# Optimization experiments

Hardware: AMD Instinct MI355X
Metric: run time of the kernel (lower is better)

The kernel has to match this reference:

```python
import math
import jax, jax.numpy as jnp
from jax import lax

D_MODEL = 1024
BATCH = 32
SEQ = 256
DEPTH = 2
DEC_BATCH = 8
DEC_SEQ = 1024
PAST_LEN = 512

GRID_W = 64
NA_HEADS = 8
HEAD_DIM = 64
NA_WIDTH = NA_HEADS * HEAD_DIM
NA_MAX_ROWS = 8
NA_COLS = 16
NA_BAND = 2 * NA_COLS
S5_GROUPS = 16
S5_GROUP_CH = 16
S5_WIDTH = S5_GROUPS * S5_GROUP_CH
S5_STATE = 64
LRU_WIDTH = 256
LRU_BLOCKS = 4
LRU_BLOCK = LRU_WIDTH // LRU_BLOCKS
LRU_C = 8.0
LRU_CONV = 4
FFN_DIM = 2816
FFN_CONV = 3
ATTN_BLOCK = 128
N_BRANCH = 3
IN_SPLITS = (NA_WIDTH, 2 * NA_WIDTH, 3 * NA_WIDTH, 3 * NA_WIDTH + S5_WIDTH,
             3 * NA_WIDTH + S5_WIDTH + LRU_WIDTH, 3 * NA_WIDTH + S5_WIDTH + 2 * LRU_WIDTH)
IN_WIDTH = 3 * NA_WIDTH + S5_WIDTH + 2 * LRU_WIDTH + N_BRANCH * D_MODEL
EPS = 1e-6
NEG_INF = -1e30


def rms_norm(x, g):
    x32 = x.astype(jnp.float32)
    y = x32 * lax.rsqrt(jnp.mean(x32 * x32, axis=-1, keepdims=True) + EPS)
    return y.astype(x.dtype) * g


def dw_conv(x, w, b, pad_left, pad_right):
    ch = x.shape[-1]
    y = lax.conv_general_dilated(x, w[:, None, :].astype(x.dtype), window_strides=(1,),
                                 padding=[(pad_left, pad_right)],
                                 dimension_numbers=('NWC', 'WIO', 'NWC'), feature_group_count=ch)
    return y + b


def linear_scan(a, b, h0, reverse):
    if reverse:
        a, b = jnp.flip(a, axis=1), jnp.flip(b, axis=1)

    def combine(left, right):
        a1, b1 = left
        a2, b2 = right
        return a1 * a2, a2 * b1 + b2

    a_cum, h_cum = lax.associative_scan(combine, (a, b), axis=1)
    h = h_cum + a_cum * h0[:, None]
    h_last = h[:, -1]
    if reverse:
        h = jnp.flip(h, axis=1)
    return h, h_last


def context_attention(q, k, v):
    bsz, length, heads, dh = q.shape
    nb = length // ATTN_BLOCK
    qb = (q * HEAD_DIM ** -0.5).reshape(bsz, nb, ATTN_BLOCK, heads, dh).swapaxes(0, 1)

    def block(qi):
        s = jnp.einsum('bqhd,bkhd->bhqk', qi, k).astype(jnp.float32)
        p = jax.nn.softmax(s, axis=-1).astype(v.dtype)
        return jnp.einsum('bhqk,bkhd->bqhd', p, v)

    out = lax.map(block, qb)
    return out.swapaxes(0, 1).reshape(bsz, length, heads * dh)


def neighbourhood_attention(q, k, v, k_ctx, v_ctx, rpb):
    bsz, length, heads, dh = q.shape
    rows = length // GRID_W
    wr = min(NA_MAX_ROWS, rows)
    ncb = GRID_W // NA_COLS
    r = jnp.arange(rows)
    row_idx = jnp.clip(r - wr // 2, 0, rows - wr)[:, None] + jnp.arange(wr)
    band0 = jnp.clip(jnp.arange(ncb) * NA_COLS - NA_COLS // 2, 0, GRID_W - NA_BAND)
    col_idx = band0[:, None] + jnp.arange(NA_BAND)
    qcol = jnp.arange(GRID_W).reshape(ncb, NA_COLS)
    win0 = jnp.clip(qcol - NA_COLS // 2, 0, GRID_W - NA_COLS)
    kc = col_idx[:, None, :]
    in_win = (kc >= win0[..., None]) & (kc < win0[..., None] + NA_COLS)
    dy = row_idx - r[:, None] + NA_MAX_ROWS - 1
    dx = jnp.clip(kc - qcol[..., None] + NA_COLS - 1, 0, 2 * NA_COLS - 2)
    bias = rpb[:, dy[:, None, None, :, None], dx[None, :, :, None, :]].astype(jnp.float32)

    k_grid = k.reshape(bsz, rows, GRID_W, heads, dh)
    v_grid = v.reshape(bsz, rows, GRID_W, heads, dh)
    gi_r = row_idx[:, :, None, None]
    gi_c = col_idx[None, None]
    kg = k_grid[:, gi_r, gi_c]
    vg = v_grid[:, gi_r, gi_c]
    qg = (q * HEAD_DIM ** -0.5).reshape(bsz, rows, ncb, NA_COLS, heads, dh)

    s_loc = jnp.einsum('brjqhd,brwjkhd->bhrjqwk', qg, kg).astype(jnp.float32) + bias
    s_loc = jnp.where(in_win[:, :, None, :], s_loc, NEG_INF)
    s_ctx = jnp.einsum('brjqhd,bchd->bhrjqc', qg, k_ctx).astype(jnp.float32)
    n_loc = wr * NA_BAND
    s = jnp.concatenate([s_loc.reshape(bsz, heads, rows, ncb, NA_COLS, n_loc), s_ctx], axis=-1)
    p = jax.nn.softmax(s, axis=-1).astype(v.dtype)
    p_loc = p[..., :n_loc].reshape(bsz, heads, rows, ncb, NA_COLS, wr, NA_BAND)
    out = (jnp.einsum('bhrjqwk,brwjkhd->brjqhd', p_loc, vg)
           + jnp.einsum('bhrjqc,bchd->brjqhd', p[..., n_loc:], v_ctx))
    return out.reshape(bsz, length, heads * dh)


def s5_mixer(u, lp, h0):
    bsz, length, _ = u.shape
    f32 = jnp.float32
    u32 = u.astype(f32).reshape(bsz, length, S5_GROUPS, S5_GROUP_CH)
    lam = lax.complex(lp['s5_lam_re'].astype(f32), lp['s5_lam_im'].astype(f32))
    step = jnp.exp(lp['s5_log_step'].astype(f32))[..., None]
    lam_bar = jnp.exp(lam * step)
    b_mat = lax.complex(lp['s5_b_re'].astype(f32), lp['s5_b_im'].astype(f32))
    b_bar = ((lam_bar - 1.0) / lam)[..., None] * b_mat[None]
    c_mat = lax.complex(lp['s5_c_re'].astype(f32), lp['s5_c_im'].astype(f32))
    bu = jnp.einsum('blgp,dgnp->dblgn', u32.astype(jnp.complex64), b_bar)
    y = lp['s5_d'].astype(f32).reshape(S5_GROUPS, S5_GROUP_CH) * u32
    finals = []
    for d, reverse in enumerate((False, True)):
        a = jnp.broadcast_to(lam_bar[d], bu[d].shape)
        h, h_last = linear_scan(a, bu[d], h0[:, d], reverse)
        y = y + jnp.einsum('blgn,gpn->blgp', h, c_mat[d]).real
        finals.append(h_last)
    y = jax.nn.gelu(y.reshape(bsz, length, S5_WIDTH))
    y = y * jax.nn.sigmoid(y @ lp['s5_w_glu'].astype(f32))
    return y.astype(u.dtype), jnp.stack(finals, axis=1)


def rglru_mixer(xr, gate, lp, h0):
    bsz, length, _ = xr.shape
    f32 = jnp.float32
    pad_l = LRU_CONV // 2
    xc = dw_conv(xr, lp['lru_conv_w'], lp['lru_conv_b'], pad_l, LRU_CONV - 1 - pad_l).astype(f32)
    xb = xc.reshape(bsz, length, LRU_BLOCKS, LRU_BLOCK)

    def block_diag_gate(w, b):
        y = jnp.einsum('blhi,dhij->dblhj', xb, w.astype(f32)).reshape(2, bsz, length, LRU_WIDTH)
        return jax.nn.sigmoid(y + b.astype(f32)[:, None, None, :])

    r = block_diag_gate(lp['lru_w_a'], lp['lru_b_a'])
    i = block_diag_gate(lp['lru_w_x'], lp['lru_b_x'])
    log_a = -LRU_C * r * jax.nn.softplus(-lp['lru_lam'].astype(f32))[:, None, None, :]
    a = jnp.exp(log_a)
    b = jnp.sqrt(-jnp.expm1(2.0 * log_a)) * (i * xc[None])
    h_f, last_f = linear_scan(a[0], b[0], h0[:, 0].astype(f32), False)
    h_b, last_b = linear_scan(a[1], b[1], h0[:, 1].astype(f32), True)
    y = (h_f + h_b) * jax.nn.gelu(gate.astype(f32))
    return y.astype(xr.dtype), jnp.stack([last_f, last_b], axis=1)


def token_mixer(h, lp, prefix):
    bsz, length, _ = h.shape
    z = h @ lp['w_in']
    q, k, v, u, xr, xg, g = jnp.split(z, IN_SPLITS, axis=-1)
    heads = (bsz, length, NA_HEADS, HEAD_DIM)
    q, k, v = q.reshape(heads), k.reshape(heads), v.reshape(heads)
    if prefix is None:
        attn = context_attention(q, k, v)
        s5_h0 = jnp.zeros((bsz, 2, S5_GROUPS, S5_STATE), jnp.complex64)
        lru_h0 = jnp.zeros((bsz, 2, LRU_WIDTH), jnp.float32)
    else:
        k_ctx, v_ctx, s5_h0, lru_h0 = prefix
        attn = neighbourhood_attention(q, k, v, k_ctx, v_ctx, lp['rpb'])
    s5_y, s5_last = s5_mixer(u, lp, s5_h0)
    lru_y, lru_last = rglru_mixer(xr, xg, lp, lru_h0)
    gates = jax.nn.sigmoid(g.reshape(bsz, length, N_BRANCH, D_MODEL).astype(jnp.float32)).astype(h.dtype)
    merged = (gates[:, :, 0] * (attn @ lp['w_br_attn'])
              + gates[:, :, 1] * (s5_y @ lp['w_br_s5'])
              + gates[:, :, 2] * (lru_y @ lp['w_br_lru']))
    return merged @ lp['w_out'], (k, v, s5_last, lru_last)


def conv_ffn(h, lp):
    a, b = jnp.split(h @ lp['ffn_w_up'], 2, axis=-1)
    a = dw_conv(a, lp['ffn_conv_w'], lp['ffn_conv_b'], FFN_CONV // 2, FFN_CONV - 1 - FFN_CONV // 2)
    return (jax.nn.gelu(a) * b) @ lp['ffn_w_down']


def layer(x, cond, lp, prefix):
    mod = jax.nn.silu(cond) @ lp['w_ada'] + lp['b_ada']
    sh1, sc1, gt1, sh2, sc2, gt2 = jnp.split(mod[:, None, :], 6, axis=-1)
    h = rms_norm(x, lp['g1']) * (1 + sc1) + sh1
    m, ctx_state = token_mixer(h, lp, prefix)
    x = x + gt1 * m
    h = rms_norm(x, lp['g2']) * (1 + sc2) + sh2
    x = x + gt2 * conv_ffn(h, lp)
    return x, ctx_state


def setup_inputs(seed: int = 0) -> dict:
    key = jax.random.key(seed)
    keys = iter(jax.random.split(key, 64))
    f32 = jnp.float32

    def nrm(shape, scale=1.0):
        return scale * jax.random.normal(next(keys), shape, f32)

    def unif(shape, lo, hi):
        return jax.random.uniform(next(keys), shape, f32, lo, hi)

    L = DEPTH
    n_idx = jnp.arange(S5_STATE, dtype=f32)
    lru_s = unif((L, 2, LRU_WIDTH), 0.9, 0.999) ** (1.0 / LRU_C)
    return {
        'x_prompt': nrm((BATCH, SEQ, D_MODEL)),
        'x_sample': nrm((DEC_BATCH, DEC_SEQ, D_MODEL)),
        'cache_k': nrm((DEC_BATCH, L, PAST_LEN, NA_HEADS, HEAD_DIM)),
        'cache_v': nrm((DEC_BATCH, L, PAST_LEN, NA_HEADS, HEAD_DIM)),
        'state_s5_re': nrm((DEC_BATCH, L, 2, S5_GROUPS, S5_STATE), 0.1),
        'state_s5_im': nrm((DEC_BATCH, L, 2, S5_GROUPS, S5_STATE), 0.1),
        'state_lru': nrm((DEC_BATCH, L, 2, LRU_WIDTH), 0.5),
        'c': nrm((DEC_BATCH, D_MODEL)),
        'c_ctx': nrm((D_MODEL,)),
        'w_ada': nrm((L, D_MODEL, 6 * D_MODEL), 0.5 * D_MODEL ** -0.5),
        'b_ada': nrm((L, 6 * D_MODEL), 0.01),
        'g_norm1': 1.0 + nrm((L, D_MODEL), 0.01),
        'g_norm2': 1.0 + nrm((L, D_MODEL), 0.01),
        'w_in': nrm((L, D_MODEL, IN_WIDTH), D_MODEL ** -0.5),
        'rpb': nrm((L, NA_HEADS, 2 * NA_MAX_ROWS - 1, 2 * NA_COLS - 1), 0.1),
        's5_lam_re': -0.5 + nrm((L, 2, S5_GROUPS, S5_STATE), 0.01),
        's5_lam_im': math.pi * n_idx + nrm((L, 2, S5_GROUPS, S5_STATE), 0.01),
        's5_log_step': jnp.log(unif((L, 2, S5_GROUPS), 0.001, 0.1)),
        's5_b_re': nrm((L, S5_GROUPS, S5_STATE, S5_GROUP_CH), (2 * S5_GROUP_CH) ** -0.5),
        's5_b_im': nrm((L, S5_GROUPS, S5_STATE, S5_GROUP_CH), (2 * S5_GROUP_CH) ** -0.5),
        's5_c_re': nrm((L, 2, S5_GROUPS, S5_GROUP_CH, S5_STATE), S5_STATE ** -0.5),
        's5_c_im': nrm((L, 2, S5_GROUPS, S5_GROUP_CH, S5_STATE), S5_STATE ** -0.5),
        's5_d': nrm((L, S5_WIDTH)),
# ... rest of the reference not shown
```

## Files before the change

kernel.hip:

```cpp
#include <hip/hip_runtime.h>
#include <hip/hip_cooperative_groups.h>
#include <stdint.h>
#include <cstdio>
namespace cg = cooperative_groups;

#define LAS __attribute__((address_space(3)))
typedef unsigned short bf16_t;
typedef short bf16x8 __attribute__((ext_vector_type(8)));
typedef float f32x4 __attribute__((ext_vector_type(4)));

struct Params {
  const float *x_prompt, *x_sample, *cache_k, *cache_v, *st_s5_re, *st_s5_im, *st_lru, *c, *c_ctx;
  const float *w_ada, *b_ada, *g1, *g2, *w_in, *rpb;
  const float *s5_lam_re, *s5_lam_im, *s5_log_step, *s5_b_re, *s5_b_im, *s5_c_re, *s5_c_im, *s5_d, *s5_w_glu;
  const float *lru_conv_w, *lru_conv_b, *lru_w_a, *lru_b_a, *lru_w_x, *lru_b_x, *lru_lam;
  const float *w_br_attn, *w_br_s5, *w_br_lru, *w_out, *ffn_w_up, *ffn_conv_w, *ffn_conv_b, *ffn_w_down, *g_final;
  float* out;
  char* ws;
};

#define OUT_NEWK 16777216
#define OUT_NEWV 25165824
#define OUT_S5RE 33554432
#define OUT_S5IM 33685504
// ... 610 lines not shown
#define S5_HS 136
#define S5_WAVE_BYTES 12800

__global__ void __launch_bounds__(512, 2) mega(Params p) {
  cg::grid_group grid = cg::this_grid();
  extern __shared__ __attribute__((aligned(16))) unsigned char dyn_lds[];
  LAS unsigned char* lds = (LAS unsigned char*)dyn_lds;
  char* smem_raw = (char*)dyn_lds;
  const int tid = threadIdx.x;
  const int lane = tid & 63, wave = tid >> 6;
  const int l15 = lane & 15, quad = lane >> 4;

  volatile LAS unsigned* xb_st = (volatile LAS unsigned*)(lds + 132096);
  if (tid == 0) { xb_st[0] = 0u; xb_st[1] = 0u; }
  __syncthreads();
  unsigned* const BAR = (unsigned*)(p.ws + WS_BAR);
  const XcdBarrier xb = xcd_barrier_post(BAR, xb_st);

  char* const WSB = p.ws;
  float* const OUTB = p.out;
#define X OUTB
#define MODALL ((float*)(WSB + WS_MOD))
#define WT ((bf16_t*)(WSB + WS_WT))
#define HBUF ((bf16_t*)(WSB + WS_HBUF))
#define UB (WSB + WS_UB)
#define QB ((bf16_t*)(WSB + WS_UB + UB_QB))
#define KB ((bf16_t*)(WSB + WS_UB + UB_KB))
#define VTC ((bf16_t*)(WSB + WS_UB + UB_VTC))
#define VTL ((bf16_t*)(WSB + WS_UB + UB_VTL))
#define U ((bf16_t*)(WSB + WS_UB + UB_U))
#define XR ((bf16_t*)(WSB + WS_UB + UB_XR))
#define XG ((bf16_t*)(WSB + WS_UB + UB_XG))
#define S5Y ((bf16_t*)(WSB + WS_UB + UB_S5Y))
#define LRUY ((bf16_t*)(WSB + WS_UB + UB_LRUY))
#define MG ((bf16_t*)(WSB + WS_UB + UB_MG))
#define KC ((bf16_t*)(WSB + WS_UB + UB_KC))
#define VCT ((bf16_t*)(WSB + WS_UB + UB_VCT))
#define G8 ((unsigned char*)(WSB + WS_UB + UB_G8))

  {
    float* sc = (float*)smem_raw;
    float* red = sc + 9 * 1024;
    if (blockIdx.x < 384) {
      for (int i = tid; i < 9 * 1024; i += 512) {
        int m = i >> 10, k = i & 1023;
        float v = (m == 0) ? p.c_ctx[k] : p.c[(m - 1) * 1024 + k];
        sc[i] = v / (1.f + __expf(-v));
      }
      __syncthreads();
      for (int item = blockIdx.x; item < 384; item += gridDim.x) {
        int l = item / 192, n0 = (item % 192) * 32;
        int cs_ = tid & 31, ks = tid >> 5;
        float a0 = 0, a1 = 0, a2 = 0, a3 = 0, a4 = 0, a5 = 0, a6 = 0, a7 = 0, a8 = 0;
        const float* w = p.w_ada + (size_t)l * 1024 * 6144 + (size_t)(ks * 64) * 6144 + n0 + cs_;
        const float* s0 = sc + ks * 64;
#pragma unroll 8
        for (int k = 0; k < 64; ++k) {
          float wv = __builtin_nontemporal_load(w + (size_t)k * 6144);
          a0 += s0[k] * wv; a1 += s0[1024 + k] * wv; a2 += s0[2048 + k] * wv; a3 += s0[3072 + k] * wv;
          a4 += s0[4096 + k] * wv; a5 += s0[5120 + k] * wv; a6 += s0[6144 + k] * wv; a7 += s0[7168 + k] * wv;
          a8 += s0[8192 + k] * wv;
        }
        red[(ks * 9 + 0) * 32 + cs_] = a0; red[(ks * 9 + 1) * 32 + cs_] = a1; red[(ks * 9 + 2) * 32 + cs_] = a2;
        red[(ks * 9 + 3) * 32 + cs_] = a3; red[(ks * 9 + 4) * 32 + cs_] = a4; red[(ks * 9 + 5) * 32 + cs_] = a5;
        red[(ks * 9 + 6) * 32 + cs_] = a6; red[(ks * 9 + 7) * 32 + cs_] = a7; red[(ks * 9 + 8) * 32 + cs_] = a8;
        __syncthreads();
        if (tid < 288) {
          int m = tid >> 5, c = tid & 31;
          float s = 0.f;
#pragma unroll
          for (int k2 = 0; k2 < 16; ++k2) s += red[(k2 * 9 + m) * 32 + c];
          MODALL[(size_t)(l * 9 + m) * 6144 + n0 + c] = s + p.b_ada[l * 6144 + n0 + c];
        }
        __syncthreads();
      }
    }
    __syncthreads();
    PH(11) convert_layer(p, 0, (float*)smem_raw, tid);
  }
  grid.sync();

  for (int l = 0; l < 2; ++l) {
    const float* MOD = MODALL + (size_t)l * 9 * 6144;
    if (l == 1) PH(11) convert_layer(p, 1, (float*)smem_raw, tid);
    PH(12) norm_phase(p, l, 0, l == 0, tid);
    GSYNC();

    float* const OUTP = p.out;
    PH(1) run_gemm(lds, HBUF, 1024, WT + WT_IN, 1024, 5120, 1024, [=](int row, int col, f32x4 v) {
      if (col < 512) {
        const float qs = 0.125f * 1.4426950408889634f;
        uint2 o; o.x = pack2(v[0] * qs, v[1] * qs); o.y = pack2(v[2] * qs, v[3] * qs);
        *(uint2*)(QB + (size_t)row * 512 + col) = o;
      } else if (col < 1024) {
        uint2 o; o.x = pack2(v[0], v[1]); o.y = pack2(v[2], v[3]);
        *(uint2*)(KB + (size_t)row * 512 + col - 512) = o;
        if (row < 8192) {
          int b = row >> 8, t = row & 255;
          *(f32x4*)(OUTP + OUT_NEWK + ((size_t)((b * 2 + l) * 256 + t)) * 512 + (col - 512)) = v;
        }
      } else if (col < 1536) {
        int c = col - 1024, h = c >> 6, d = c & 63;
        if (row < 8192) {
          int b = row >> 8, t = row & 255;
          bf16_t* vp = VTC + ((size_t)((b * 8 + h) * 64 + d)) * 256 + t;
          vp[0] = f2bf(v[0]); vp[256] = f2bf(v[1]); vp[512] = f2bf(v[2]); vp[768] = f2bf(v[3]);
          *(f32x4*)(OUTP + OUT_NEWV + ((size_t)((b * 2 + l) * 256 + t)) * 512 + c) = v;
        } else {
          int b = (row - 8192) >> 10, t = (row - 8192) & 1023;
          bf16_t* vp = VTL + ((size_t)((b * 8 + h) * 64 + d)) * 1024 + t;
          vp[0] = f2bf(v[0]); vp[1024] = f2bf(v[1]); vp[2048] = f2bf(v[2]); vp[3072] = f2bf(v[3]);
        }
      } else if (col < 2048) {
        uint2 o; o.x = pack2(v[0], v[1]); o.y = pack2(v[2], v[3]);
        bf16_t* dst = col < 1792 ? U + (size_t)row * 256 + (col - 1536) : XR + (size_t)row * 256 + (col - 1792);
        *(uint2*)dst = o;
      } else {
        uint32_t q0 = (uint32_t)(sigmoidf_(v[0]) * 255.f + 0.5f), q1 = (uint32_t)(sigmoidf_(v[1]) * 255.f + 0.5f);
        uint32_t q2 = (uint32_t)(sigmoidf_(v[2]) * 255.f + 0.5f), q3 = (uint32_t)(sigmoidf_(v[3]) * 255.f + 0.5f);
        *(uint32_t*)(G8 + (size_t)row * 3072 + (col - 2048)) = q0 | (q1 << 8) | (q2 << 16) | (q3 << 24);
      }
    });
    GSYNC();

    PH(15) run_gemm(lds, HBUF, 1024, WT + WT_IN + (size_t)5120 * 1024, 1024, 256, 1024, [=](int row, int col, f32x4 v) {
      uint2 o; o.x = pack2(v[0], v[1]); o.y = pack2(v[2], v[3]);
      *(uint2*)(XG + (size_t)row * 256 + col) = o;
    }, 64);
    PH(2) for (;;) {
      LAUNDER_TID();
      if (tid == 0) xb_st[2] = xb_add(&BAR[XB_WQ(l * 2 + 0)], 1u);
      __syncthreads();
      const int item0 = (int)xb_st[2];
      __syncthreads();
      if (item0 >= 800 * (((REP_MASK >> 2) & 1) + 1)) break;
      int item = item0 % 800;
      int kind, sub;
      if (item < 32) { kind = 0; sub = 128 + item; }
      else if (item < 288) { kind = 1; sub = item - 32; }
      else if (item < 416) { kind = 0; sub = item - 288; }
      else if (item < 672) { kind = 2; sub = item - 416; }
      else { kind = 3; sub = item - 672; }
      if (kind == 0) {
        int s = sub >> 2, gq = sub & 3;
        int g = gq * 4 + (wave >> 1), dir = wave & 1;
        int L = s < 32 ? 256 : 1024;
        int row0 = s < 32 ? s * 256 : 8192 + (s - 32) * 1024;
        float* BUs = (float*)(smem_raw + wave * S5_WAVE_BYTES);
        bf16_t* Hs = (bf16_t*)(smem_raw + wave * S5_WAVE_BYTES + 8448);
        float lbr, lbi;
        {
          float cr, ci;
          s5_disc(p, l, dir, g, lane, lbr, lbi, cr, ci);
        }
        bf16x8 bfrag[8];
#pragma unroll
        for (int nb = 0; nb < 4; ++nb) {
          int n2 = nb * 16 + l15;
          float t0, t1, cr, ci;
          s5_disc(p, l, dir, g, n2, t0, t1, cr, ci);
          union { uint4 u; bf16x8 v; } fr_, fi_;
          fr_.u = make_uint4(0, 0, 0, 0); fi_.u = make_uint4(0, 0, 0, 0);
          if (quad < 2) {
            const float* br = p.s5_b_re + ((size_t)(l * 16 + g) * 64 + n2) * 16 + quad * 8;
            const float* bi = p.s5_b_im + ((size_t)(l * 16 + g) * 64 + n2) * 16 + quad * 8;
            float4 r0 = *(const float4*)br, r1 = *(const float4*)(br + 4);
            float4 i0 = *(const float4*)bi, i1 = *(const float4*)(bi + 4);
            fr_.u.x = pack2(cr * r0.x - ci * i0.x, cr * r0.y - ci * i0.y);
            fr_.u.y = pack2(cr * r0.z - ci * i0.z, cr * r0.w - ci * i0.w);
            fr_.u.z = pack2(cr * r1.x - ci * i1.x, cr * r1.y - ci * i1.y);
            fr_.u.w = pack2(cr * r1.z - ci * i1.z, cr * r1.w - ci * i1.w);
            fi_.u.x = pack2(cr * i0.x + ci * r0.x, cr * i0.y + ci * r0.y);
            fi_.u.y = pack2(cr * i0.z + ci * r0.z, cr * i0.w + ci * r0.w);
            fi_.u.z = pack2(cr * i1.x + ci * r1.x, cr * i1.y + ci * r1.y);
            fi_.u.w = pack2(cr * i1.z + ci * r1.z, cr * i1.w + ci * r1.w);
          }
          bfrag[nb] = fr_.v; bfrag[4 + nb] = fi_.v;
        }
        bf16x8 cfrag[4];
#pragma unroll
        for (int ks = 0; ks < 4; ++ks) {
          const float* cp = (ks < 2 ? p.s5_c_re : p.s5_c_im) + (size_t)((l * 2 + dir) * 16 + g) * 1024 + l15 * 64 + (ks & 1) * 32 + quad * 8;
          float sg = ks < 2 ? 1.f : -1.f;
          float4 c0 = *(const float4*)cp, c1 = *(const float4*)(cp + 4);
          union { uint4 u; bf16x8 v; } cf;
          cf.u.x = pack2(sg * c0.x, sg * c0.y); cf.u.y = pack2(sg * c0.z, sg * c0.w);
          cf.u.z = pack2(sg * c1.x, sg * c1.y); cf.u.w = pack2(sg * c1.z, sg * c1.w);
          cfrag[ks] = cf.v;
        }
        float hr = 0.f, hi = 0.f;
        if (s >= 32) {
          int si = ((((s - 32) * 2 + l) * 2 + dir) * 16 + g) * 64 + lane;
          hr = p.st_s5_re[si]; hi = p.st_s5_im[si];
        }
        bf16_t* ydst = dir == 0 ? S5Y : MG;
        __syncthreads();
        auto load_u = [&](int kb) -> uint4 {
          uint4 r = make_uint4(0, 0, 0, 0);
          int k = kb * 16 + l15;
          int t = dir ? (L - 1 - k) : k;
          if (quad < 2) r = *(const uint4*)(U + (size_t)(row0 + t) * 256 + g * 16 + quad * 8);
          return r;
        };
        uint4 ucur = load_u(0);
        const int nkb = L / 16;
        for (int kb = 0; kb < nkb; ++kb) {
          uint4 unext = make_uint4(0, 0, 0, 0);
          if (kb + 1 < nkb) unext = load_u(kb + 1);
          union { uint4 u; bf16x8 v; } uf;
          uf.u = ucur;
#pragma unroll
          for (int cb = 0; cb < 8; ++cb) {
            f32x4 a = {0.f, 0.f, 0.f, 0.f};
            a = __builtin_amdgcn_mfma_f32_16x16x32_bf16(uf.v, bfrag[cb], a, 0, 0, 0);
#pragma unroll
            for (int e = 0; e < 4; ++e) BUs[(quad * 4 + e) * S5_BUS + cb * 16 + l15] = a[e];
          }
          __builtin_amdgcn_wave_barrier();
#pragma unroll
          for (int i = 0; i < 16; ++i) {
            float bur = BUs[i * S5_BUS + lane], bui = BUs[i * S5_BUS + 64 + lane];
            float nr = lbr * hr - lbi * hi + bur;
            float ni = lbr * hi + lbi * hr + bui;
            hr = nr; hi = ni;
            Hs[i * S5_HS + lane] = f2bf(hr);
            Hs[i * S5_HS + 64 + lane] = f2bf(hi);
          }
          __builtin_amdgcn_wave_barrier();
          {
            f32x4 y = {0.f, 0.f, 0.f, 0.f};
#pragma unroll
            for (int ks = 0; ks < 4; ++ks) {
              bf16x8 hf = *(const bf16x8*)(Hs + l15 * S5_HS + ks * 32 + quad * 8);
              y = __builtin_amdgcn_mfma_f32_16x16x32_bf16(hf, cfrag[ks], y, 0, 0, 0);
            }
#pragma unroll
            for (int e = 0; e < 4; ++e) {
              int k = kb * 16 + quad * 4 + e;
              int t = dir ? (L - 1 - k) : k;
              ydst[(size_t)(row0 + t) * 256 + g * 16 + l15] = f2bf(y[e]);
            }
          }
          __builtin_amdgcn_wave_barrier();
          ucur = unext;
        }
        if (s < 32) {
          int oi = (((s * 2 + l) * 2 + dir) * 16 + g) * 64 + lane;
          p.out[OUT_S5RE + oi] = hr;
          p.out[OUT_S5IM + oi] = hi;
        }
        __syncthreads();
        {
          const float* dptr = p.s5_d + l * 256 + gq * 64;
#pragma unroll 4
          for (int idx = tid; idx < L * 8; idx += 512) {
            int t = idx >> 3, c8 = (idx & 7) * 8;
            size_t off = (size_t)(row0 + t) * 256 + gq * 64 + c8;
            uint4 yf = *(const uint4*)(S5Y + off), yb = *(const uint4*)(MG + off), uu = *(const uint4*)(U + off);
            float4 d0 = *(const float4*)(dptr + c8), d1 = *(const float4*)(dptr + c8 + 4);
            uint4 o;
            o.x = pack2(gelu_(lo2f(yf.x) + lo2f(yb.x) + d0.x * lo2f(uu.x)), gelu_(hi2f(yf.x) + hi2f(yb.x) + d0.y * hi2f(uu.x)));
            o.y = pack2(gelu_(lo2f(yf.y) + lo2f(yb.y) + d0.z * lo2f(uu.y)), gelu_(hi2f(yf.y) + hi2f(yb.y) + d0.w * hi2f(uu.y)));
            o.z = pack2(gelu_(lo2f(yf.z) + lo2f(yb.z) + d1.x * lo2f(uu.z)), gelu_(hi2f(yf.z) + hi2f(yb.z) + d1.y * hi2f(uu.z)));
            o.w = pack2(gelu_(lo2f(yf.w) + lo2f(yb.w) + d1.z * lo2f(uu.w)), gelu_(hi2f(yf.w) + hi2f(yb.w) + d1.w * hi2f(uu.w)));
            *(uint4*)(S5Y + off) = o;
          }
        }
        __syncthreads();
      } else if (kind == 1 || kind == 2) {
        bf16_t* KS = (bf16_t*)smem_raw;
        bf16_t* VS = (bf16_t*)(smem_raw + 65536);
        int b, h, nkeys, vss, kgld, rp = 0;
        const bf16_t *kg, *vg;
        if (kind == 2) { h = sub & 7; b = sub >> 3; nkeys = 256; vss = 264; kg = KB + (size_t)(b * 256) * 512 + h * 64; kgld = 512; vg = VTC + (size_t)((b * 8 + h) * 64) * 256; }
        else { rp = sub & 3; h = (sub >> 2) & 7; b = sub >> 5; nkeys = 512; vss = 520; kg = KC + (size_t)((b * 8 + h) * 512) * 64; kgld = 64; vg = VCT + (size_t)((b * 8 + h) * 64) * 512; }
        for (int idx = tid; idx < nkeys * 8; idx += 512) {
          int key = idx >> 3, ch = idx & 7;
          uint4 v = *(const uint4*)(kg + (size_t)key * kgld + ch * 8);
          *(uint4*)(KS + key * 64 + ((ch ^ (key & 7)) * 8)) = v;
        }
        {
          const int cpr = nkeys >> 3, sh = (kind == 2) ? 5 : 6;
          for (int idx = tid; idx < 64 * cpr; idx += 512) {
            int d = idx >> sh, ch = idx & (cpr - 1);
            uint4 v = *(const uint4*)(vg + (size_t)d * nkeys + ch * 8);
            *(uint4*)(VS + d * vss + ch * 8) = v;
          }
        }
        __syncthreads();
        {
          AttnState st0, st1;
#pragma unroll
          for (int db = 0; db < 4; ++db) { st0.o[db] = f32x4{0.f, 0.f, 0.f, 0.f}; st1.o[db] = f32x4{0.f, 0.f, 0.f, 0.f}; }
          st0.m = -1e30f; st0.lsum = 0.f; st1.m = -1e30f; st1.lsum = 0.f;
          bf16x8 qf0[2], qf1[2];
          bf16_t *orow0, *orow1;
          int r0 = 0, r1 = 0, j = 0, band0 = 0, qcol = 0, win0 = 0, nloc = 0;
          const float* rp_ = p.rpb;
          int tok0 = 0;
          if (kind == 2) {
            orow0 = QB + (size_t)(b * 256 + wave * 16 + l15) * 512 + h * 64;
            orow1 = orow0 + (size_t)128 * 512;
          } else {
            r0 = rp * 4 + (wave >> 2); r1 = r0 + 2;
            j = wave & 3;
            tok0 = 8192 + b * 1024;
            orow0 = QB + (size_t)(tok0 + r0 * 64 + j * 16 + l15) * 512 + h * 64;
            orow1 = orow0 + (size_t)128 * 512;
            band0 = min(max(j * 16 - 8, 0), 32);
            qcol = j * 16 + l15;
            win0 = min(max(qcol - 8, 0), 48);
            rp_ = p.rpb + (size_t)(l * 8 + h) * 15 * 31;
            nloc = 8;
          }
          qf0[0] = *(const bf16x8*)(orow0 + quad * 8); qf0[1] = *(const bf16x8*)(orow0 + 32 + quad * 8);
          qf1[0] = *(const bf16x8*)(orow1 + quad * 8); qf1[1] = *(const bf16x8*)(orow1 + 32 + quad * 8);
          auto softmax_pv = [&](AttnState& st, float (&sc_)[8], const bf16x8 (&va)[4]) {
            float tm = sc_[0];
#pragma unroll
            for (int i = 1; i < 8; ++i) tm = fmaxf(tm, sc_[i]);
            tm = quad_max(tm);
            if (__builtin_amdgcn_ballot_w64(tm > st.m + 8.f)) {
              float mn = fmaxf(st.m, tm);
              float alpha = __builtin_amdgcn_exp2f(st.m - mn);
              st.m = mn;
              st.lsum *= alpha;
#pragma unroll
              for (int db = 0; db < 4; ++db) { st.o[db][0] *= alpha; st.o[db][1] *= alpha; st.o[db][2] *= alpha; st.o[db][3] *= alpha; }
            }
            float pv[8];
            float ps = 0.f;
#pragma unroll
            for (int i = 0; i < 8; ++i) { pv[i] = __builtin_amdgcn_exp2f(sc_[i] - st.m); ps += pv[i]; }
            st.lsum += ps;
            union { uint4 u; bf16x8 v; } pb;
            pb.u.x = pack2(pv[0], pv[1]); pb.u.y = pack2(pv[2], pv[3]); pb.u.z = pack2(pv[4], pv[5]); pb.u.w = pack2(pv[6], pv[7]);
#pragma unroll
            for (int db = 0; db < 4; ++db) st.o[db] = __builtin_amdgcn_mfma_f32_16x16x32_bf16(va[db], pb.v, st.o[db], 0, 0, 0);
          };
          const int nct = nkeys >> 5;
          for (int t = 0; t < nct; ++t) {
            bf16x8 kf[4];
#pragma unroll
            for (int half = 0; half < 2; ++half) {
              int key = t * 32 + half * 16 + l15;
              const bf16_t* kr = KS + key * 64;
              kf[half * 2] = *(const bf16x8*)(kr + ((quad ^ (key & 7)) * 8));
              kf[half * 2 + 1] = *(const bf16x8*)(kr + (((quad + 4) ^ (key & 7)) * 8));
            }
            bf16x8 va[4];
#pragma unroll
            for (int db = 0; db < 4; ++db) {
              const bf16_t* vp = VS + (db * 16 + l15) * vss + t * 32 + quad * 4;
              uint2 lo = *(const uint2*)vp, hi = *(const uint2*)(vp + 16);
              union { uint4 u; bf16x8 v; } x; x.u.x = lo.x; x.u.y = lo.y; x.u.z = hi.x; x.u.w = hi.y;
              va[db] = x.v;
            }
            float sa[8], sb[8];
#pragma unroll
            for (int half = 0; half < 2; ++half) {
              f32x4 a0 = {0.f, 0.f, 0.f, 0.f}, a1 = {0.f, 0.f, 0.f, 0.f};
              a0 = __builtin_amdgcn_mfma_f32_16x16x32_bf16(kf[half * 2], qf0[0], a0, 0, 0, 0);
              a1 = __builtin_amdgcn_mfma_f32_16x16x32_bf16(kf[half * 2], qf1[0], a1, 0, 0, 0);
              a0 = __builtin_amdgcn_mfma_f32_16x16x32_bf16(kf[half * 2 + 1], qf0[1], a0, 0, 0, 0);
              a1 = __builtin_amdgcn_mfma_f32_16x16x32_bf16(kf[half * 2 + 1], qf1[1], a1, 0, 0, 0);
#pragma unroll
              for (int e = 0; e < 4; ++e) { sa[half * 4 + e] = a0[e]; sb[half * 4 + e] = a1[e]; }
            }
            softmax_pv(st0, sa, va);
            softmax_pv(st1, sb, va);
          }
          auto run_local = [&](AttnState& st, const bf16x8 (&qf)[2], int r) {
            const int rbase = min(max(r - 4, 0), 8);
            const bf16_t* k2 = KB + (size_t)(tok0 + rbase * 64 + band0) * 512 + h * 64;
            const bf16_t* v2 = VTL + (size_t)((b * 8 + h) * 64) * 1024 + rbase * 64 + band0;
            auto load_k = [&](int w, bf16x8 (&kk)[4]) {
              const bf16_t* kb_ = k2 + (size_t)(w * 64) * 512;
#pragma unroll
              for (int half = 0; half < 2; ++half) {
                const bf16_t* kp = kb_ + (size_t)(half * 16 + l15) * 512 + quad * 8;
                kk[half * 2] = *(const bf16x8*)kp;
                kk[half * 2 + 1] = *(const bf16x8*)(kp + 32);
              }
            };
            auto do_local = [&](int w, const bf16x8 (&kk)[4]) {
              uint2 vv[8];
              {
                const bf16_t* vt_ = v2 + w * 64;
#pragma unroll
                for (int db = 0; db < 4; ++db) {
                  const bf16_t* vp = vt_ + (size_t)(db * 16 + l15) * 1024 + quad * 4;
                  vv[db * 2] = *(const uint2*)vp;
                  vv[db * 2 + 1] = *(const uint2*)(vp + 16);
                }
              }
              float sc_[8];
#pragma unroll
              for (int half = 0; half < 2; ++half) {
                f32x4 acc = {0.f, 0.f, 0.f, 0.f};
                acc = __builtin_amdgcn_mfma_f32_16x16x32_bf16(kk[half * 2], qf[0], acc, 0, 0, 0);
                acc = __builtin_amdgcn_mfma_f32_16x16x32_bf16(kk[half * 2 + 1], qf[1], acc, 0, 0, 0);
#pragma unroll
                for (int e = 0; e < 4; ++e) sc_[half * 4 + e] = acc[e];
              }
              int rr = rbase + w;
              int dy = rr - r + 7;
#pragma unroll
              for (int i = 0; i < 8; ++i) {
                int kc = band0 + (i >> 2) * 16 + quad * 4 + (i & 3);
                bool valid = (kc >= win0) && (kc < win0 + 16);
                int dx = min(max(kc - qcol + 15, 0), 30);
                float bias = rp_[dy * 31 + dx] * 1.4426950408889634f;
                sc_[i] = valid ? sc_[i] + bias : -1e30f;
              }
              bf16x8 va[4];
#pragma unroll
              for (int db = 0; db < 4; ++db) {
                union { uint4 u; bf16x8 v; } x; x.u.x = vv[db * 2].x; x.u.y = vv[db * 2].y; x.u.z = vv[db * 2 + 1].x; x.u.w = vv[db * 2 + 1].y;
                va[db] = x.v;
              }
              softmax_pv(st, sc_, va);
            };
            bf16x8 kA[4], kB[4];
            load_k(0, kA);
#pragma unroll 1
            for (int w = 0; w < 8; w += 2) {
              load_k(w + 1, kB);
              do_local(w, kA);
              if (w + 2 < 8) load_k(w + 2, kA);
              do_local(w + 1, kB);
            }
          };
          if (nloc) { run_local(st0, qf0, r0); run_local(st1, qf1, r1); }
          {
            float inv0 = __builtin_amdgcn_rcpf(quad_sum(st0.lsum)), inv1 = __builtin_amdgcn_rcpf(quad_sum(st1.lsum));
#pragma unroll
            for (int db = 0; db < 4; ++db) {
              uint2 pk;
              pk.x = pack2(st0.o[db][0] * inv0, st0.o[db][1] * inv0);
              pk.y = pack2(st0.o[db][2] * inv0, st0.o[db][3] * inv0);
              *(uint2*)(orow0 + db * 16 + quad * 4) = pk;
              pk.x = pack2(st1.o[db][0] * inv1, st1.o[db][1] * inv1);
              pk.y = pack2(st1.o[db][2] * inv1, st1.o[db][3] * inv1);
              *(uint2*)(orow1 + db * 16 + quad * 4) = pk;
            }
          }
        }
      } else {
        int ch = tid & 255;
        int r0 = sub * 128 + (tid >> 8) * 64;
        int L = r0 < 8192 ? 256 : 1024;
        float w0 = p.lru_conv_w[l * 1024 + ch], w1 = p.lru_conv_w[l * 1024 + 256 + ch];
        float w2 = p.lru_conv_w[l * 1024 + 512 + ch], w3 = p.lru_conv_w[l * 1024 + 768 + ch];
        float cb = p.lru_conv_b[l * 256 + ch];
#pragma unroll 1
        for (int c0 = 0; c0 < 64; c0 += 16) {
          int rc = r0 + c0;
          int tc = rc & (L - 1);
          const bf16_t* xp = XR + (size_t)rc * 256 + ch;
          float xv[19];
#pragma unroll
          for (int i = 0; i < 19; ++i) {
            int tt = tc + i - 2;
            xv[i] = (tt >= 0 && tt < L) ? bf2f(xp[(i - 2) * 256]) : 0.f;
          }
#pragma unroll
          for (int i = 0; i < 16; ++i)
            LRUY[(size_t)(rc + i) * 256 + ch] = f2bf(cb + w0 * xv[i] + w1 * xv[i + 1] + w2 * xv[i + 2] + w3 * xv[i + 3]);
        }
      }
    }
    GSYNC();

    const float* const lba = p.lru_b_a + l * 512;
    const float* const lbx = p.lru_b_x + l * 512;
    PH(3) run_gemm(lds, LRUY, 256, WT + WT_LRU, 256, 1024, 256, [=](int row, int col, f32x4 v) {
      int dir = col >> 9, gate = (col >> 8) & 1, ch = col & 255;
      f32x4 bias = *(const f32x4*)((gate ? lbx : lba) + dir * 256 + ch);
      float s0 = sigmoidf_(v[0] + bias[0]), s1 = sigmoidf_(v[1] + bias[1]), s2 = sigmoidf_(v[2] + bias[2]), s3 = sigmoidf_(v[3] + bias[3]);
      if (gate) {
        uint2 xc = *(const uint2*)(LRUY + (size_t)row * 256 + ch);
        s0 *= lo2f(xc.x); s1 *= hi2f(xc.x); s2 *= lo2f(xc.y); s3 *= hi2f(xc.y);
      }
      uint2 o; o.x = pack2(s0, s1); o.y = pack2(s2, s3);
      *(uint2*)(MG + (size_t)row * 1024 + col) = o;
    });
    __builtin_amdgcn_sched_barrier(0);
    __builtin_amdgcn_sched_barrier(0);
    PH(10) run_gemm(lds, S5Y, 256, WT + WT_GLU, 256, 256, 256, [=](int row, int col, f32x4 v) {
      uint2 yy = *(const uint2*)(S5Y + (size_t)row * 256 + col);
      uint2 o;
      o.x = pack2(lo2f(yy.x) * sigmoidf_(v[0]), hi2f(yy.x) * sigmoidf_(v[1]));
      o.y = pack2(lo2f(yy.y) * sigmoidf_(v[2]), hi2f(yy.y) * sigmoidf_(v[3]));
      *(uint2*)(U + (size_t)row * 256 + col) = o;
    });
    GSYNC();

    PH(4) for (;;) {
      LAUNDER_TID();
      if (tid == 0) xb_st[2] = xb_add(&BAR[XB_WQ(l * 2 + 1)], 1u);
      __syncthreads();
      const int qi = (int)xb_st[2];
      __syncthreads();
      if (qi >= 320) break;
      const int item = qi < 64 ? 256 + qi : qi - 64;
      const int s = item >> 3, ch0 = (item & 7) * 32;
      const int L = s < 32 ? 256 : 1024;
      const int Lq = L >> 3;
      const int row0 = s < 32 ? s * 256 : 8192 + (s - 32) * 1024;
      const int dir = lane >> 5, q = wave;
      const int ch = ch0 + (lane & 31);
      float* E_ = (float*)smem_raw;
      float* PT = E_ + 512;
      float* CAR = PT + 512;
      float lam = p.lru_lam[l * 512 + dir * 256 + ch];
      float sp = log1pf(expf(-lam));
      float h = 0.f, P = 1.f;
      bf16_t* base = MG + dir * 512 + ch;
      {
        const int kbeg = q * Lq, kend = (q + 1) * Lq;
        uint32_t cur[8], nxt[8];
        auto ld8 = [&](int kb, uint32_t (&d)[8]) {
#pragma unroll
          for (int i = 0; i < 8; ++i) {
            int k = kb + i;
            int t = dir ? (L - 1 - k) : k;
            const bf16_t* qq = base + (size_t)(row0 + t) * 1024;
            d[i] = (uint32_t)qq[0] | ((uint32_t)qq[256] << 16);
          }
        };
        ld8(kbeg, cur);
        for (int kb = kbeg; kb < kend; kb += 8) {
          if (kb + 8 < kend) ld8(kb + 8, nxt);
          float hv[8], pv_[8];
#pragma unroll
          for (int i = 0; i < 8; ++i) {
            float rvv = lo2f(cur[i]), xvv = hi2f(cur[i]);
            float la = -8.f * rvv * sp;
            float a = __expf(la);
            float x2 = 2.f * la;
            float ser = -x2 * (1.f + x2 * (0.5f + x2 * (0.16666667f + x2 * (0.041666668f + x2 * (0.0083333338f + x2 * 0.0013888889f)))));
            float om = x2 > -0.25f ? ser : 1.f - a * a;
            float bm = __builtin_amdgcn_sqrtf(fmaxf(om, 0.f)) * xvv;
            h = a * h + bm;
            P = a * P;
            hv[i] = h; pv_[i] = P;
          }
#pragma unroll
          for (int i = 0; i < 8; ++i) {
            int k = kb + i;
            int t = dir ? (L - 1 - k) : k;
            bf16_t* qq = base + (size_t)(row0 + t) * 1024;
            uint32_t pk = pack2(hv[i], pv_[i]);
            qq[0] = (bf16_t)(pk & 0xffffu);
            qq[256] = (bf16_t)(pk >> 16);
          }
#pragma unroll
          for (int i = 0; i < 8; ++i) cur[i] = nxt[i];
        }
      }
      E_[wave * 64 + lane] = h;
      PT[wave * 64 + lane] = P;
      __syncthreads();
      {
        float c = 0.f;
        if (s >= 32) c = p.st_lru[(((s - 32) * 2 + l) * 2 + dir) * 256 + ch];
        for (int q2 = 0; q2 < q; ++q2) c = PT[q2 * 64 + lane] * c + E_[q2 * 64 + lane];
        CAR[wave * 64 + lane] = c;
        if (q == 7 && s < 32) p.out[OUT_LRU + ((s * 2 + l) * 2 + dir) * 256 + ch] = P * c + h;
      }
      __syncthreads();
      {
#pragma unroll 2
        for (int idx = tid; idx < L * 4; idx += 512) {
          int t = idx >> 2, c8 = (idx & 3) * 8;
          int qf_ = t / Lq, qb_ = (L - 1 - t) / Lq;
          size_t row = row0 + t;
          const bf16_t* mp = MG + row * 1024 + ch0 + c8;
          uint4 h0 = *(const uint4*)mp, p0 = *(const uint4*)(mp + 256), h1 = *(const uint4*)(mp + 512), p1 = *(const uint4*)(mp + 768);
          uint4 gg = *(const uint4*)(XG + row * 256 + ch0 + c8);
          const float* cf = CAR + qf_ * 64 + c8;
          const float* cbk = CAR + qb_ * 64 + 32 + c8;
          float4 cf0 = *(const float4*)cf, cf1 = *(const float4*)(cf + 4), cb0 = *(const float4*)cbk, cb1 = *(const float4*)(cbk + 4);
          uint4 o;
          o.x = pack2((lo2f(h0.x) + lo2f(p0.x) * cf0.x + lo2f(h1.x) + lo2f(p1.x) * cb0.x) * gelu_(lo2f(gg.x)),
                      (hi2f(h0.x) + hi2f(p0.x) * cf0.y + hi2f(h1.x) + hi2f(p1.x) * cb0.y) * gelu_(hi2f(gg.x)));
          o.y = pack2((lo2f(h0.y) + lo2f(p0.y) * cf0.z + lo2f(h1.y) + lo2f(p1.y) * cb0.z) * gelu_(lo2f(gg.y)),
                      (hi2f(h0.y) + hi2f(p0.y) * cf0.w + hi2f(h1.y) + hi2f(p1.y) * cb0.w) * gelu_(hi2f(gg.y)));
          o.z = pack2((lo2f(h0.z) + lo2f(p0.z) * cf1.x + lo2f(h1.z) + lo2f(p1.z) * cb1.x) * gelu_(lo2f(gg.z)),
                      (hi2f(h0.z) + hi2f(p0.z) * cf1.y + hi2f(h1.z) + hi2f(p1.z) * cb1.y) * gelu_(hi2f(gg.z)));
          o.w = pack2((lo2f(h0.w) + lo2f(p0.w) * cf1.z + lo2f(h1.w) + lo2f(p1.w) * cb1.z) * gelu_(lo2f(gg.w)),
                      (hi2f(h0.w) + hi2f(p0.w) * cf1.w + hi2f(h1.w) + hi2f(p1.w) * cb1.w) * gelu_(hi2f(gg.w)));
          *(uint4*)(LRUY + row * 256 + ch0 + c8) = o;
        }
      }
      __syncthreads();
    }
    GSYNC();

    PH(5) {
      pg8::StaticOrder S; S.init(16384, 1024, gridDim.x, blockIdx.x);
      int k0 = 512, k12 = 256;
      asm volatile("" : "+s"(k0), "+s"(k12));
      const unsigned char* const Gp = G8;
      bf16_t* const MGp = MG;
      pg8::gemm_phase_seg(lds, QB, U, LRUY, WT + WT_BRA, WT + WT_BRS, WT + WT_BRL, k0, k12, S,
        pg8::make_epi_seg(
          [=](int row, int col, int seg) -> uint2 {
            const unsigned char* gp = Gp + (size_t)row * 3072 + col;
            uint2 r;
            r.x = *(const uint32_t*)(gp + seg * 1024);
            r.y = *(const uint32_t*)(gp + (seg < 2 ? seg + 1 : 2) * 1024);
            return r;
          },
          [=](int row, int col, f32x4& v, int seg, uint2 g) {
          const uint32_t ga = g.x, gb = g.y;
          float a0 = (float)max((int)(ga & 255u), 1), a1 = (float)max((int)((ga >> 8) & 255u), 1);
          float a2 = (float)max((int)((ga >> 16) & 255u), 1), a3 = (float)max((int)(ga >> 24), 1);
          if (seg < 2) {
            float b0 = (float)max((int)(gb & 255u), 1), b1 = (float)max((int)((gb >> 8) & 255u), 1);
            float b2 = (float)max((int)((gb >> 16) & 255u), 1), b3 = (float)max((int)(gb >> 24), 1);
            v[0] = v[0] * (a0 * __builtin_amdgcn_rcpf(b0)); v[1] = v[1] * (a1 * __builtin_amdgcn_rcpf(b1)); v[2] = v[2] * (a2 * __builtin_amdgcn_rcpf(b2)); v[3] = v[3] * (a3 * __builtin_amdgcn_rcpf(b3));
          } else {
            const float sc_ = 1.f / 255.f;
            uint2 o; o.x = pack2(v[0] * (a0 * sc_), v[1] * (a1 * sc_)); o.y = pack2(v[2] * (a2 * sc_), v[3] * (a3 * sc_));
            *(uint2*)(MGp + (size_t)row * 1024 + col) = o;
          }
        }));
    }
    GSYNC();

    const float* const xin0 = p.x_prompt;
    const float* const xin1 = p.x_sample;
    PH(6) run_gemm(lds, MG, 1024, WT + WT_OUT, 1024, 1024, 1024, [=](int row, int col, f32x4 v) {
      f32x4 gt = *(const f32x4*)(MOD + (size_t)modrow(row) * 6144 + 2048 + col);
      const float* xs = l == 0 ? (row < 8192 ? xin0 + (size_t)row * 1024 : xin1 + (size_t)(row - 8192) * 1024) : X + (size_t)row * 1024;
      f32x4 xv = *(const f32x4*)(xs + col);
      *(f32x4*)(X + (size_t)row * 1024 + col) = xv + gt * v;
    });
    GSYNC();

    PH(13) norm_phase(p, l, 1, false, tid);
    GSYNC();

    bf16_t* const FAB = (bf16_t*)UB;
    PH(7) run_gemm(lds, HBUF, 1024, WT + WT_UP, 1024, 5632, 1024, [=](int row, int col, f32x4 v) {
      uint2 o; o.x = pack2(v[0], v[1]); o.y = pack2(v[2], v[3]);
      *(uint2*)(FAB + (size_t)row * 5632 + col) = o;
    });
    GSYNC();

    {
      LAUNDER_TID();
      const float* const fcw = p.ffn_conv_w + l * 3 * 2816;
      const float* const fcb = p.ffn_conv_b + l * 2816;
      for (int it = blockIdx.x * 512 + tid; it < 1024 * 352; it += gridDim.x * 512) {
        int rb = it / 352, cc = it - rb * 352;
        int r0 = rb * 16, col = cc * 8;
        int L = r0 < 8192 ? 256 : 1024;
        int t0 = r0 & (L - 1);
        const float* cw = fcw + col;
        float4 w0a = *(const float4*)cw, w0b = *(const float4*)(cw + 4);
        float4 w1a = *(const float4*)(cw + 2816), w1b = *(const float4*)(cw + 2820);
        float4 w2a = *(const float4*)(cw + 5632), w2b = *(const float4*)(cw + 5636);
        float4 cba = *(const float4*)(fcb + col), cbb = *(const float4*)(fcb + col + 4);
        const bf16_t* ap = FAB + (size_t)r0 * 5632 + col;
        bf16_t* bp = FAB + (size_t)r0 * 5632 + 2816 + col;
        uint4 am1 = make_uint4(0, 0, 0, 0);
        if (t0 > 0) am1 = *(const uint4*)(ap - 5632);
        uint4 a0 = *(const uint4*)ap;
        const bool tail_ok = (t0 + 16 < L);
#pragma unroll 1
        for (int i0 = 0; i0 < 16; i0 += 4) {
          uint4 an[4], bb[4];
#pragma unroll
          for (int jj = 0; jj < 4; ++jj) {
            int i = i0 + jj;
            an[jj] = make_uint4(0, 0, 0, 0);
            if (i < 15 || tail_ok) an[jj] = *(const uint4*)(ap + (size_t)(i + 1) * 5632);
            bb[jj] = *(const uint4*)(bp + (size_t)i * 5632);
          }
#pragma unroll
          for (int jj = 0; jj < 4; ++jj) {
            uint4 o;
            {
              float x0 = cba.x + w0a.x * lo2f(am1.x) + w1a.x * lo2f(a0.x) + w2a.x * lo2f(an[jj].x);
              float x1 = cba.y + w0a.y * hi2f(am1.x) + w1a.y * hi2f(a0.x) + w2a.y * hi2f(an[jj].x);
              o.x = pack2(gelu_(x0) * lo2f(bb[jj].x), gelu_(x1) * hi2f(bb[jj].x));
              float x2 = cba.z + w0a.z * lo2f(am1.y) + w1a.z * lo2f(a0.y) + w2a.z * lo2f(an[jj].y);
              float x3 = cba.w + w0a.w * hi2f(am1.y) + w1a.w * hi2f(a0.y) + w2a.w * hi2f(an[jj].y);
              o.y = pack2(gelu_(x2) * lo2f(bb[jj].y), gelu_(x3) * hi2f(bb[jj].y));
              float x4 = cbb.x + w0b.x * lo2f(am1.z) + w1b.x * lo2f(a0.z) + w2b.x * lo2f(an[jj].z);
              float x5 = cbb.y + w0b.y * hi2f(am1.z) + w1b.y * hi2f(a0.z) + w2b.y * hi2f(an[jj].z);
              o.z = pack2(gelu_(x4) * lo2f(bb[jj].z), gelu_(x5) * hi2f(bb[jj].z));
              float x6 = cbb.z + w0b.z * lo2f(am1.w) + w1b.z * lo2f(a0.w) + w2b.z * lo2f(an[jj].w);
              float x7 = cbb.w + w0b.w * hi2f(am1.w) + w1b.w * hi2f(a0.w) + w2b.w * hi2f(an[jj].w);
              o.w = pack2(gelu_(x6) * lo2f(bb[jj].w), gelu_(x7) * hi2f(bb[jj].w));
            }
            *(uint4*)(bp + (size_t)(i0 + jj) * 5632) = o;
            am1 = a0; a0 = an[jj];
          }
        }
      }
    }
    GSYNC();

    PH(9) run_gemm(lds, FAB + 2816, 5632, WT + WT_DOWN, 2816, 1024, 2816, [=](int row, int col, f32x4 v) {
      f32x4 gt = *(const f32x4*)(MOD + (size_t)modrow(row) * 6144 + 5120 + col);
      f32x4* xp = (f32x4*)(X + (size_t)row * 1024 + col);
      *xp = *xp + gt * v;
    });
    GSYNC();
  }

  {
  LAUNDER_TID();
  for (int r = blockIdx.x * 8 + wave; r < 16384; r += gridDim.x * 8) {
    float* xr = X + (size_t)r * 1024;
    float4 v[4];
    float ss = 0.f;
#pragma unroll
    for (int i = 0; i < 4; ++i) {
      v[i] = *(const float4*)(xr + i * 256 + lane * 4);
      ss += v[i].x * v[i].x + v[i].y * v[i].y + v[i].z * v[i].z + v[i].w * v[i].w;
    }
#pragma unroll
    for (int o = 32; o >= 1; o >>= 1) ss += __shfl_xor(ss, o);
    float rstd = rsqrtf(ss * (1.f / 1024.f) + 1e-6f);
#pragma unroll
    for (int i = 0; i < 4; ++i) {
      int c = i * 256 + lane * 4;
      float4 gg = *(const float4*)(p.g_final + c);
      float4 o;
      o.x = v[i].x * rstd * gg.x; o.y = v[i].y * rstd * gg.y; o.z = v[i].z * rstd * gg.z; o.w = v[i].w * rstd * gg.w;
      *(float4*)(xr + c) = o;
    }
// ... 28 lines not shown
```

Baseline: 2.265 ms.

## Pair adjacent query rows per wave to share neighbourhood K/V loads

```diff
diff --git a/kernel.hip b/kernel.hip
--- a/kernel.hip
+++ b/kernel.hip
@@ -936,11 +936,11 @@
             orow0 = QB + (size_t)(b * 256 + wave * 16 + l15) * 512 + h * 64;
             orow1 = orow0 + (size_t)128 * 512;
           } else {
-            r0 = rp * 4 + (wave >> 2); r1 = r0 + 2;
+            r0 = rp * 4 + (wave >> 2) * 2; r1 = r0 + 1;
             j = wave & 3;
             tok0 = 8192 + b * 1024;
             orow0 = QB + (size_t)(tok0 + r0 * 64 + j * 16 + l15) * 512 + h * 64;
-            orow1 = orow0 + (size_t)128 * 512;
+            orow1 = orow0 + (size_t)64 * 512;
             band0 = min(max(j * 16 - 8, 0), 32);
             qcol = j * 16 + l15;
             win0 = min(max(qcol - 8, 0), 48);
@@ -1004,12 +1004,13 @@
             softmax_pv(st0, sa, va);
             softmax_pv(st1, sb, va);
           }
-          auto run_local = [&](AttnState& st, const bf16x8 (&qf)[2], int r) {
-            const int rbase = min(max(r - 4, 0), 8);
-            const bf16_t* k2 = KB + (size_t)(tok0 + rbase * 64 + band0) * 512 + h * 64;
-            const bf16_t* v2 = VTL + (size_t)((b * 8 + h) * 64) * 1024 + rbase * 64 + band0;
-            auto load_k = [&](int w, bf16x8 (&kk)[4]) {
-              const bf16_t* kb_ = k2 + (size_t)(w * 64) * 512;
+          if (nloc) {
+            const int rb0 = min(max(r0 - 4, 0), 8), rb1 = min(max(r1 - 4, 0), 8);
+            const int nu = rb1 + 8 - rb0;
+            const bf16_t* k2 = KB + (size_t)(tok0 + rb0 * 64 + band0) * 512 + h * 64;
+            const bf16_t* v2 = VTL + (size_t)((b * 8 + h) * 64) * 1024 + rb0 * 64 + band0;
+            auto load_k = [&](int u, bf16x8 (&kk)[4]) {
+              const bf16_t* kb_ = k2 + (size_t)(u * 64) * 512;
 #pragma unroll
               for (int half = 0; half < 2; ++half) {
                 const bf16_t* kp = kb_ + (size_t)(half * 16 + l15) * 512 + quad * 8;
@@ -1017,17 +1018,7 @@
                 kk[half * 2 + 1] = *(const bf16x8*)(kp + 32);
               }
             };
-            auto do_local = [&](int w, const bf16x8 (&kk)[4]) {
-              uint2 vv[8];
-              {
-                const bf16_t* vt_ = v2 + w * 64;
-#pragma unroll
-                for (int db = 0; db < 4; ++db) {
-                  const bf16_t* vp = vt_ + (size_t)(db * 16 + l15) * 1024 + quad * 4;
-                  vv[db * 2] = *(const uint2*)vp;
-                  vv[db * 2 + 1] = *(const uint2*)(vp + 16);
-                }
-              }
+            auto one_tile = [&](AttnState& st, const bf16x8 (&qf)[2], int r, int rr, const bf16x8 (&kk)[4], const bf16x8 (&va)[4]) {
               float sc_[8];
 #pragma unroll
               for (int half = 0; half < 2; ++half) {
@@ -1037,7 +1028,6 @@
 #pragma unroll
                 for (int e = 0; e < 4; ++e) sc_[half * 4 + e] = acc[e];
               }
-              int rr = rbase + w;
               int dy = rr - r + 7;
 #pragma unroll
               for (int i = 0; i < 8; ++i) {
@@ -1047,25 +1037,31 @@
                 float bias = rp_[dy * 31 + dx] * 1.4426950408889634f;
                 sc_[i] = valid ? sc_[i] + bias : -1e30f;
               }
-              bf16x8 va[4];
-#pragma unroll
-              for (int db = 0; db < 4; ++db) {
-                union { uint4 u; bf16x8 v; } x; x.u.x = vv[db * 2].x; x.u.y = vv[db * 2].y; x.u.z = vv[db * 2 + 1].x; x.u.w = vv[db * 2 + 1].y;
-                va[db] = x.v;
-              }
               softmax_pv(st, sc_, va);
             };
-            bf16x8 kA[4], kB[4];
-            load_k(0, kA);
+            auto do_row = [&](int u, const bf16x8 (&kk)[4]) {
+              bf16x8 va[4];
+              {
+                const bf16_t* vt_ = v2 + u * 64;
+#pragma unroll
+                for (int db = 0; db < 4; ++db) {
+                  const bf16_t* vp = vt_ + (size_t)(db * 16 + l15) * 1024 + quad * 4;
+                  uint2 lo = *(const uint2*)vp, hi = *(const uint2*)(vp + 16);
+                  union { uint4 u4; bf16x8 v; } x; x.u4.x = lo.x; x.u4.y = lo.y; x.u4.z = hi.x; x.u4.w = hi.y;
+                  va[db] = x.v;
+                }
+              }
+              const int rr = rb0 + u;
+              if (u < 8) one_tile(st0, qf0, r0, rr, kk, va);
+              if (rr >= rb1) one_tile(st1, qf1, r1, rr, kk, va);
+            };
 #pragma unroll 1
-            for (int w = 0; w < 8; w += 2) {
-              load_k(w + 1, kB);
-              do_local(w, kA);
-              if (w + 2 < 8) load_k(w + 2, kA);
-              do_local(w + 1, kB);
+            for (int u = 0; u < nu; ++u) {
+              bf16x8 kk[4];
+              load_k(u, kk);
+              do_row(u, kk);
             }
-          };
-          if (nloc) { run_local(st0, qf0, r0); run_local(st1, qf1, r1); }
+          }
           {
             float inv0 = __builtin_amdgcn_rcpf(quad_sum(st0.lsum)), inv1 = __builtin_amdgcn_rcpf(quad_sum(st1.lsum));
 #pragma unroll
```

Measured after the change: 2.237 ms. Within noise of the previous version (-1.3%).
